# Optimization experiments

Hardware: AMD Instinct MI355X
Metric: run time of the kernel (lower is better)

## Reference

```python
"""Hybrid decoder trunk: DEPTH layers of a Griffin-style parallel-branch hybrid block.

Each layer:
  h = RMSNorm(x)
  z = h @ W_in   (single combined projection; columns partitioned among all branches and the branch gates)
  branch A: chunked causal gMLP spatial gating (chunks of 128, 4 channel groups, lower-triangular 128x128 W_s)
  branch B: conv(4) -> RG-LRU (block-diagonal gates, a_t = sigmoid(L)^(8 r_t)) times GeLU gate branch
  branch C: sliding-window (128) GQA with QK-norm, partial rotary (first 16 of 64 dims, theta 5e5), per-head sinks
  branch D: 4-head cross-attention into 256 memory tokens (QK-norm, no rotary)
  each branch -> D_MODEL via its block of W_branch; merged as sum_b sigmoid(gate_b(h)) * p_b; then W_out; residual add
  x = x + W2 relu(W1 RMSNorm(x))^2   (squared-ReLU MLP, hidden 4*D_MODEL)

Inputs: x (BATCH, SEQ, D_MODEL), mem (BATCH, 256, D_MODEL), per-layer weights stacked on a leading DEPTH axis.
Output: (BATCH, SEQ, D_MODEL).
"""
import jax, jax.numpy as jnp
from jax import lax
import numpy as np

D_MODEL = 1024
BATCH = 2
SEQ = 8192
DEPTH = 4

N_MEM = 256
EPS = 1e-6
N_BRANCH = 4
BRANCH_W = D_MODEL // 2
GM_W = BRANCH_W
GM_GROUPS = 4
GM_CHUNK = 128
LRU_W = BRANCH_W
LRU_BLOCKS = 8
LRU_CONV = 4
LRU_C = 8.0
HEAD_DIM = 64
SWA_HEADS = BRANCH_W // HEAD_DIM
SWA_KV = 2
WINDOW = 128
ROPE_THETA = 500000.0
ROT_DIM = HEAD_DIM // 4
XA_HEADS = 4
XA_DIM = BRANCH_W // XA_HEADS
D_FF = 4 * D_MODEL

IN_SIZES = [2 * GM_W, 2 * LRU_W, SWA_HEADS * HEAD_DIM, SWA_KV * HEAD_DIM, SWA_KV * HEAD_DIM,
            XA_HEADS * XA_DIM, N_BRANCH * D_MODEL]
D_IN = sum(IN_SIZES)
IN_SPLITS = [int(v) for v in np.cumsum(IN_SIZES)[:-1]]


def rmsnorm(x, g):
    xf = x.astype(jnp.float32)
    y = xf * lax.rsqrt(jnp.mean(xf * xf, axis=-1, keepdims=True) + EPS)
    return (y * g.astype(jnp.float32)).astype(x.dtype)


def rope_tables(seq):
    pos = jnp.arange(seq, dtype=jnp.float32)
    inv = ROPE_THETA ** (-jnp.arange(0, ROT_DIM, 2, dtype=jnp.float32) / ROT_DIM)
    ang = pos[:, None] * inv[None, :]
    return jnp.cos(ang), jnp.sin(ang)


def partial_rope(x, cos, sin):
    xf = x.astype(jnp.float32)
    half = ROT_DIM // 2
    x1, x2, xp = xf[..., :half], xf[..., half:ROT_DIM], xf[..., ROT_DIM:]
    c = cos[None, :, None, :]
    s = sin[None, :, None, :]
    out = jnp.concatenate([x1 * c - x2 * s, x2 * c + x1 * s, xp], axis=-1)
    return out.astype(x.dtype)


def gmlp_branch(z, v_gain, ws, bs):
    B, S, _ = z.shape
    z = jax.nn.gelu(z)
    u, v = jnp.split(z, 2, axis=-1)
    v = rmsnorm(v, v_gain)
    nc = S // GM_CHUNK
    v = v.reshape(B, nc, GM_CHUNK, GM_GROUPS, GM_W // GM_GROUPS)
    causal = jnp.tril(jnp.ones((GM_CHUNK, GM_CHUNK), dtype=bool))
    w = jnp.where(causal[None], ws, jnp.zeros_like(ws))
    s = jnp.einsum('gts,bnsgc->bntgc', w, v) + bs.T[:, :, None]
    return u * s.reshape(B, S, GM_W)


def rglru_branch(z, conv_w, conv_b, wr, br, wi, bi, lam):
    B, S, _ = z.shape
    xb, gb = jnp.split(z, 2, axis=-1)
    xp = jnp.pad(xb, ((0, 0), (LRU_CONV - 1, 0), (0, 0)))
    xc = conv_b + xp[:, 0:S] * conv_w[0]
    for k in range(1, LRU_CONV):
        xc = xc + xp[:, k:k + S] * conv_w[k]
    xh = xc.reshape(B, S, LRU_BLOCKS, LRU_W // LRU_BLOCKS)
    r_gate = jax.nn.sigmoid(jnp.einsum('bshi,hij->bshj', xh, wr).reshape(B, S, LRU_W) + br)
    i_gate = jax.nn.sigmoid(jnp.einsum('bshi,hij->bshj', xh, wi).reshape(B, S, LRU_W) + bi)
    log_a = -LRU_C * r_gate.astype(jnp.float32) * jax.nn.softplus(-lam.astype(jnp.float32))
    a = jnp.exp(log_a)
    mult = jnp.sqrt(-jnp.expm1(2.0 * log_a))
    b_in = xc.astype(jnp.float32) * i_gate.astype(jnp.float32) * mult

    def combine(lhs, rhs):
        a1, b1 = lhs
        a2, b2 = rhs
        return a1 * a2, a2 * b1 + b2

    _, h = lax.associative_scan(combine, (a, b_in), axis=1)
    return jax.nn.gelu(gb) * h.astype(gb.dtype)


def swa_branch(q, k, v, q_gain, k_gain, sinks, cos, sin):
    B, S, _ = q.shape
    G = SWA_HEADS // SWA_KV
    nb = S // WINDOW
    q = partial_rope(rmsnorm(q.reshape(B, S, SWA_HEADS, HEAD_DIM), q_gain), cos, sin)
    k = partial_rope(rmsnorm(k.reshape(B, S, SWA_KV, HEAD_DIM), k_gain), cos, sin)
    v = v.reshape(B, S, SWA_KV, HEAD_DIM)
    qb = q.reshape(B, nb, WINDOW, SWA_KV, G, HEAD_DIM)
    kb = k.reshape(B, nb, WINDOW, SWA_KV, HEAD_DIM)
    vb = v.reshape(B, nb, WINDOW, SWA_KV, HEAD_DIM)
    pad = ((0, 0), (1, 0), (0, 0), (0, 0), (0, 0))
    kk = jnp.concatenate([jnp.pad(kb, pad)[:, :-1], kb], axis=2)
    vv = jnp.concatenate([jnp.pad(vb, pad)[:, :-1], vb], axis=2)
    scores = jnp.einsum('bnikgd,bnjkd->bnkgij', qb, kk).astype(jnp.float32) * (HEAD_DIM ** -0.5)
    qi = jnp.arange(WINDOW)[:, None]
    kj = jnp.arange(2 * WINDOW)[None, :]
    diff = qi + WINDOW - kj
    band = (diff >= 0) & (diff < WINDOW)
    first_ok = (jnp.arange(nb)[:, None, None] > 0) | (kj[None] >= WINDOW)
    valid = band[None] & first_ok
    scores = jnp.where(valid[None, :, None, None], scores, -jnp.inf)
    sink = sinks.astype(jnp.float32).reshape(SWA_KV, G)[None, None, :, :, None, None]
    m = jnp.maximum(jnp.max(scores, axis=-1, keepdims=True), sink)
    p = jnp.exp(scores - m)
    p = p / (jnp.sum(p, axis=-1, keepdims=True) + jnp.exp(sink - m))
    o = jnp.einsum('bnkgij,bnjkd->bnikgd', p.astype(vv.dtype), vv)
    return o.reshape(B, S, SWA_HEADS * HEAD_DIM)


def cross_branch(q, mem_n, w_kv, q_gain, k_gain):
    B, S, _ = q.shape
    M = mem_n.shape[1]
    q = rmsnorm(q.reshape(B, S, XA_HEADS, XA_DIM), q_gain)
    k, v = jnp.split(mem_n @ w_kv, 2, axis=-1)
    k = rmsnorm(k.reshape(B, M, XA_HEADS, XA_DIM), k_gain)
    v = v.reshape(B, M, XA_HEADS, XA_DIM)
    s = jnp.einsum('bshd,bmhd->bhsm', q, k).astype(jnp.float32) * (XA_DIM ** -0.5)
    p = jax.nn.softmax(s, axis=-1)
    o = jnp.einsum('bhsm,bmhd->bshd', p.astype(v.dtype), v)
    return o.reshape(B, S, XA_HEADS * XA_DIM)


def setup_inputs(seed: int = 0) -> dict:
    key = jax.random.key(seed)
    ks = jax.random.split(key, 32)
    f32 = jnp.float32
    nrm = lambda k, shape, scale: jax.random.normal(k, shape, f32) * scale
    gain = lambda k, shape: 1.0 + 0.01 * jax.random.normal(k, shape, f32)
    L = DEPTH
    a_c = jax.random.uniform(ks[12], (L, LRU_W), f32, 0.9, 0.999)
    a0 = a_c ** (1.0 / LRU_C)
    lam = jnp.log(a0) - jnp.log1p(-a0)
    return {
        "x": nrm(ks[0], (BATCH, SEQ, D_MODEL), 1.0),
        "mem": nrm(ks[1], (BATCH, N_MEM, D_MODEL), 1.0),
        "norm_mix": gain(ks[2], (L, D_MODEL)),
        "norm_mem": gain(ks[3], (L, D_MODEL)),
        "norm_mlp": gain(ks[4], (L, D_MODEL)),
        "w_in": nrm(ks[5], (L, D_MODEL, D_IN), D_MODEL ** -0.5),
        "b_gate": nrm(ks[6], (L, N_BRANCH, D_MODEL), 0.01),
        "gm_v_gain": gain(ks[7], (L, GM_W)),
        "gm_ws": nrm(ks[8], (L, GM_GROUPS, GM_CHUNK, GM_CHUNK), GM_CHUNK ** -0.5),
        "gm_bs": gain(ks[9], (L, GM_GROUPS, GM_CHUNK)),
        "lru_conv_w": nrm(ks[10], (L, LRU_CONV, LRU_W), LRU_CONV ** -0.5),
        "lru_conv_b": nrm(ks[11], (L, LRU_W), 0.01),
        "lru_wr": nrm(ks[13], (L, LRU_BLOCKS, LRU_W // LRU_BLOCKS, LRU_W // LRU_BLOCKS), (LRU_W // LRU_BLOCKS) ** -0.5),
        "lru_br": nrm(ks[14], (L, LRU_W), 0.01),
        "lru_wi": nrm(ks[15], (L, LRU_BLOCKS, LRU_W // LRU_BLOCKS, LRU_W // LRU_BLOCKS), (LRU_W // LRU_BLOCKS) ** -0.5),
        "lru_bi": nrm(ks[16], (L, LRU_W), 0.01),
        "lru_lambda": lam,
        "swa_q_gain": gain(ks[17], (L, HEAD_DIM)),
        "swa_k_gain": gain(ks[18], (L, HEAD_DIM)),
        "swa_sinks": nrm(ks[19], (L, SWA_HEADS), 0.5),
        "w_mem_kv": nrm(ks[20], (L, D_MODEL, 2 * XA_HEADS * XA_DIM), D_MODEL ** -0.5),
        "xa_q_gain": gain(ks[21], (L, XA_DIM)),
        "xa_k_gain": gain(ks[22], (L, XA_DIM)),
        "w_branch": nrm(ks[23], (L, N_BRANCH, BRANCH_W, D_MODEL), BRANCH_W ** -0.5),
        "w_out": nrm(ks[24], (L, D_MODEL, D_MODEL), D_MODEL ** -0.5),
        "w_ff1": nrm(ks[25], (L, D_MODEL, D_FF), D_MODEL ** -0.5),
        "w_ff2": nrm(ks[26], (L, D_FF, D_MODEL), D_FF ** -0.5),
    }


def reference(x, mem, norm_mix, norm_mem, norm_mlp, w_in, b_gate, gm_v_gain, gm_ws, gm_bs,
              lru_conv_w, lru_conv_b, lru_wr, lru_br, lru_wi, lru_bi, lru_lambda,
              swa_q_gain, swa_k_gain, swa_sinks, w_mem_kv, xa_q_gain, xa_k_gain,
              w_branch, w_out, w_ff1, w_ff2):
    B, S, D = x.shape
    cos, sin = rope_tables(S)
    for l in range(DEPTH):
        h = rmsnorm(x, norm_mix[l])
        z = h @ w_in[l]
        z_gm, z_lru, q_s, k_s, v_s, q_x, z_gate = jnp.split(z, IN_SPLITS, axis=-1)
        mem_n = rmsnorm(mem, norm_mem[l])
        o_gm = gmlp_branch(z_gm, gm_v_gain[l], gm_ws[l], gm_bs[l])
        o_lru = rglru_branch(z_lru, lru_conv_w[l], lru_conv_b[l], lru_wr[l], lru_br[l],
                             lru_wi[l], lru_bi[l], lru_lambda[l])
        o_swa = swa_branch(q_s, k_s, v_s, swa_q_gain[l], swa_k_gain[l], swa_sinks[l], cos, sin)
        o_xa = cross_branch(q_x, mem_n, w_mem_kv[l], xa_q_gain[l], xa_k_gain[l])
        o = jnp.stack([o_gm, o_lru, o_swa, o_xa], axis=2)
        p = jnp.einsum('bsnc,ncd->bsnd', o, w_branch[l])
        g = jax.nn.sigmoid(z_gate.reshape(B, S, N_BRANCH, D) + b_gate[l])
        x = x + jnp.sum(g * p, axis=2) @ w_out[l]
        h = rmsnorm(x, norm_mlp[l])
        x = x + jnp.square(jax.nn.relu(h @ w_ff1[l])) @ w_ff2[l]
    return x
```

## Files before the change

### kernel.hip

```cpp
#include <hip/hip_runtime.h>
#include <hip/hip_cooperative_groups.h>
#include <cstdio>
#include <cstdint>
namespace cg = cooperative_groups;

#define LAS __attribute__((address_space(3)))
#define GAS __attribute__((address_space(1)))
typedef unsigned short bf16_t;
typedef short bf16x8 __attribute__((ext_vector_type(8)));
typedef float f32x4 __attribute__((ext_vector_type(4)));
typedef unsigned u32x4 __attribute__((ext_vector_type(4)));
typedef unsigned u32x2 __attribute__((ext_vector_type(2)));

constexpr int M = 16384, D = 1024, DIN = 7424, NZA = 3328, NZG = 4096, FF = 4096, DEPTH = 4, NO = 2048;
constexpr float EPS = 1e-6f;
constexpr size_t MiB = 1u << 20;
constexpr size_t WS_CTL = 0, CTL_ZERO_BYTES = 64 * 1024;
constexpr size_t WS_WIN = 2 * MiB, WS_WBR = 17 * MiB, WS_WOUT = 21 * MiB, WS_WFF1 = 23 * MiB, WS_WFF2 = 31 * MiB, WS_WKV = 39 * MiB;
constexpr size_t WS_MEMN = 47 * MiB, WS_MEMKV = 48 * MiB, WS_SSQ = 52 * MiB, WS_CARRY = 53 * MiB, WS_XB = 54 * MiB;
constexpr size_t WS_ZA = 86 * MiB, WS_S = 86 * MiB, WS_MB = 150 * MiB, WS_ZG = 190 * MiB, WS_O = 318 * MiB, WS_LY = 382 * MiB, WS_LP = 414 * MiB, WS_MEMK = 446 * MiB, WS_MEMVT = 448 * MiB, WS_SPL = 450 * MiB, WS_END = 451 * MiB;
static_assert(WS_ZA + (size_t)M * NZA * 2 <= WS_ZG && WS_MB + (size_t)M * D * 2 <= WS_ZG && WS_WIN + (size_t)DIN * D * 2 <= WS_WBR, "ws map");

constexpr int LDS_BYTES = 147456, MISC_OFF = LDS_BYTES - 256;

__device__ __forceinline__ float bf2f(bf16_t h) { return __uint_as_float((unsigned)h << 16); }
__device__ __forceinline__ unsigned f2bf(float f) { unsigned u = __float_as_uint(f); return (u + 0x7fffu + ((u >> 16) & 1u)) >> 16; }
__device__ __forceinline__ unsigned pk2(float lo, float hi) { return f2bf(lo) | (f2bf(hi) << 16); }
__device__ __forceinline__ unsigned cvt_pk_bf16(float lo, float hi) { unsigned r; asm volatile("v_cvt_pk_bf16_f32 %0, %1, %2" : "=v"(r) : "v"(lo), "v"(hi)); return r; }
#define UNPACK8(VV, f, o) do { (f)[(o) + 0] = __uint_as_float((VV)[0] << 16); (f)[(o) + 1] = __uint_as_float((VV)[0] & 0xffff0000u); (f)[(o) + 2] = __uint_as_float((VV)[1] << 16); (f)[(o) + 3] = __uint_as_float((VV)[1] & 0xffff0000u); \
    (f)[(o) + 4] = __uint_as_float((VV)[2] << 16); (f)[(o) + 5] = __uint_as_float((VV)[2] & 0xffff0000u); (f)[(o) + 6] = __uint_as_float((VV)[3] << 16); (f)[(o) + 7] = __uint_as_float((VV)[3] & 0xffff0000u); } while (0)
#define PACK8(f, o) ((u32x4){pk2((f)[(o) + 0], (f)[(o) + 1]), pk2((f)[(o) + 2], (f)[(o) + 3]), pk2((f)[(o) + 4], (f)[(o) + 5]), pk2((f)[(o) + 6], (f)[(o) + 7])})
__device__ __forceinline__ float gelu_t(float x) { const float u = 0.7978845608028654f * (x + 0.044715f * x * x * x); return x * __builtin_amdgcn_rcpf(1.f + __expf(-2.f * u)); }
__device__ __forceinline__ float sigmoid_f(float x) { return __builtin_amdgcn_rcpf(1.f + __expf(-x)); }
__device__ __forceinline__ float row_rstd(const float* ssq, int row) {
    const f32x4* p = (const f32x4*)(ssq + (size_t)row * 16);
    const f32x4 a = p[0], b = p[1], c = p[2], d = p[3];
    const float s = (((a.x + a.y) + (a.z + a.w)) + ((b.x + b.y) + (b.z + b.w))) + (((c.x + c.y) + (c.z + c.w)) + ((d.x + d.y) + (d.z + d.w)));
    return rsqrtf(s * (1.f / 1024.f) + EPS);
}
#define LDS_WAIT() asm volatile("s_waitcnt lgkmcnt(0)" ::: "memory")
__device__ __forceinline__ int opaque_tid() { int t = threadIdx.x; asm volatile("" : "+v"(t)); return t; }

namespace pg8 {
constexpr int BM = 256, BK = 64, HALF = 128, HTB = HALF * BK * 2, STAGE_BYTES = 8 * HTB, NXCD = 8, WGM = 8;
__host__ __device__ __forceinline__ int lds_byte(int r, int c) { const int st = (r >> 4) * 2 + (c >> 5), rr = r & 15, cc = c & 31, ob = rr * 64 + cc * 2; return st * 1024 + (ob ^ (((ob >> 9) & 1) << 5)); }
__host__ __device__ __forceinline__ void stage_rc(int b, int& R, int& C) { const int st = b / 1024, sb = b % 1024, swz = sb ^ (((sb >> 9) & 1) << 5); R = (st >> 1) * 16 + swz / 64; C = (st & 1) * 32 + (swz % 64) / 2; }
__host__ __device__ __forceinline__ int perm32(int rho) { const int n = rho >> 4, i = rho & 15; return 8 * (i >> 2) + 4 * n + (i & 3); }

struct Unit { int pm, pn, b; };
struct Gemm { const bf16_t* A; const bf16_t* Bt; };

struct SchedStd {
    int nM, nN, nwg, G, c; size_t as, bs;
    __device__ void init(int M_, int N_, int G_, int c_, int lda, int ldb) { nM = M_ / BM; nN = N_ / BM; nwg = nM * nN; G = G_; c = c_; as = (size_t)BM * lda * 2; bs = (size_t)BM * ldb * 2; }
    __device__ bool tile(long L, Unit& u) const {
        if (L >= nwg) return false;
        int wgid = (int)L; { const int q = nwg / NXCD, r = nwg % NXCD, xcd = wgid % NXCD, off = wgid / NXCD; wgid = (xcd < r ? xcd * (q + 1) : r * (q + 1) + (xcd - r) * q) + off; }
        const int nig = WGM * nN, gid = wgid / nig, fm = gid * WGM, gsz = (nM - fm) < WGM ? (nM - fm) : WGM;
        u.pm = fm + ((wgid % nig) % gsz); u.pn = (wgid % nig) / gsz; u.b = 0; return true;
    }
    __device__ bool next(int i, Unit& u) const { return tile((long)i * G + c, u); }
    __device__ size_t aoff(const Unit& u) const { return (size_t)u.pm * as; }
    __device__ size_t boff(const Unit& u) const { return (size_t)u.pn * bs; }
};
struct SchedMerge {
    SchedStd t;
    __device__ bool next(int i, Unit& u) const { if (!t.tile((long)(i >> 2) * t.G + t.c, u)) return false; u.b = i & 3; return true; }
    __device__ size_t aoff(const Unit& u) const { return (size_t)u.pm * t.as + (size_t)u.b * 1024; }
    __device__ size_t boff(const Unit& u) const { return (size_t)u.pn * t.bs + (size_t)u.b * 1024; }
};
struct SchedKV {
    int c;
    __device__ bool next(int i, Unit& u) const { if (i > 0 || c >= 32) return false; u.b = c >> 3; u.pm = (c & 7) >> 2; u.pn = c & 3; return true; }
    __device__ size_t aoff(const Unit& u) const { return (size_t)u.pm * 256 * 1024 * 2; }
    __device__ size_t boff(const Unit& u) const { return ((size_t)u.b * 1024 + (size_t)u.pn * 256) * 1024 * 2; }
};

struct EpiZ {
    static constexpr bool PERM = true, KEEPS = false;
    bf16_t* za; bf16_t* zg; const float* ssq; const float* bgate;
    __device__ __forceinline__ void operator()(const f32x4 (&acc)[2][2][4][2], const Unit& u, int wr, int wc, int fr, int fq) const {
        const int row0 = u.pm * BM + wr * 64 + fr, pn = u.pn;
        bf16_t* base; int ldc, colt, mode;
        if (pn < 13) { base = za; ldc = NZA; colt = pn * 256; mode = (pn < 4 || pn == 6 || pn == 7) ? 1 : 0; }
        else { base = zg; ldc = NZG; colt = (pn - 13) * 256; mode = 2; }
        const int col0 = colt + wc * 32 + 8 * fq;
        f32x4 bv[2][2];
#pragma unroll
        for (int bj = 0; bj < 2; ++bj)
#pragma unroll
            for (int n = 0; n < 2; ++n) bv[bj][n] = (mode == 2) ? *(const f32x4*)(bgate + col0 + bj * HALF + 4 * n) : (f32x4){0.f, 0.f, 0.f, 0.f};
#pragma unroll
        for (int ai = 0; ai < 2; ++ai)
#pragma unroll
            for (int m = 0; m < 4; ++m) {
                const int row = row0 + ai * HALF + m * 16; const float rs = row_rstd(ssq, row);
                bf16_t* rowp = base + (size_t)row * ldc + col0;
#pragma unroll
                for (int bj = 0; bj < 2; ++bj) {
                    f32x4 v0 = acc[ai][bj][m][0] * rs, v1 = acc[ai][bj][m][1] * rs;
                    if (mode == 1) {
#pragma unroll
                        for (int e = 0; e < 4; ++e) { v0[e] = gelu_t(v0[e]); v1[e] = gelu_t(v1[e]); }
                    } else if (mode == 2) {
                        v0 = v0 + bv[bj][0]; v1 = v1 + bv[bj][1];
#pragma unroll
                        for (int e = 0; e < 4; ++e) { v0[e] = sigmoid_f(v0[e]); v1[e] = sigmoid_f(v1[e]); }
                    }
                    u32x4 w; w.x = cvt_pk_bf16(v0[0], v0[1]); w.y = cvt_pk_bf16(v0[2], v0[3]); w.z = cvt_pk_bf16(v1[0], v1[1]); w.w = cvt_pk_bf16(v1[2], v1[3]);
                    *(u32x4*)(rowp + bj * HALF) = w;
                }
                asm volatile("" ::: "memory");
            }
    }
};
struct EpiFF1 {
    static constexpr bool PERM = true, KEEPS = false;
    bf16_t* f; const float* ssq;
    __device__ __forceinline__ void operator()(const f32x4 (&acc)[2][2][4][2], const Unit& u, int wr, int wc, int fr, int fq) const {
        const int row0 = u.pm * BM + wr * 64 + fr, col0 = u.pn * BM + wc * 32 + 8 * fq;
#pragma unroll
        for (int ai = 0; ai < 2; ++ai)
#pragma unroll
            for (int m = 0; m < 4; ++m) {
                const int row = row0 + ai * HALF + m * 16; const float rs = row_rstd(ssq, row);
                bf16_t* rowp = f + (size_t)row * FF + col0;
#pragma unroll
                for (int bj = 0; bj < 2; ++bj) {
                    f32x4 v0 = acc[ai][bj][m][0] * rs, v1 = acc[ai][bj][m][1] * rs;
#pragma unroll
                    for (int e = 0; e < 4; ++e) { const float a = fmaxf(v0[e], 0.f), b = fmaxf(v1[e], 0.f); v0[e] = a * a; v1[e] = b * b; }
                    u32x4 w; w.x = cvt_pk_bf16(v0[0], v0[1]); w.y = cvt_pk_bf16(v0[2], v0[3]); w.z = cvt_pk_bf16(v1[0], v1[1]); w.w = cvt_pk_bf16(v1[2], v1[3]);
                    *(u32x4*)(rowp + bj * HALF) = w;
                }
                asm volatile("" ::: "memory");
            }
    }
};
struct EpiRes {
    static constexpr bool PERM = true, KEEPS = false;
    float* x; bf16_t* xb; float* ssq;
    __device__ __forceinline__ void operator()(const f32x4 (&acc)[2][2][4][2], const Unit& u, int wr, int wc, int fr, int fq) const {
        const int row0 = u.pm * BM + wr * 64 + fr, col0 = u.pn * BM + wc * 32 + 8 * fq;
#pragma unroll
        for (int ai = 0; ai < 2; ++ai)
#pragma unroll
            for (int m = 0; m < 4; ++m) {
                const int row = row0 + ai * HALF + m * 16; float ss = 0.f;
#pragma unroll
                for (int bj = 0; bj < 2; ++bj) {
                    float* xp = x + (size_t)row * D + col0 + bj * HALF;
                    const f32x4 v0 = *(const f32x4*)xp + acc[ai][bj][m][0], v1 = *(const f32x4*)(xp + 4) + acc[ai][bj][m][1];
                    *(f32x4*)xp = v0; *(f32x4*)(xp + 4) = v1;
                    ss += (v0[0] * v0[0] + v0[1] * v0[1]) + (v0[2] * v0[2] + v0[3] * v0[3]) + (v1[0] * v1[0] + v1[1] * v1[1]) + (v1[2] * v1[2] + v1[3] * v1[3]);
                    u32x4 w; w.x = cvt_pk_bf16(v0[0], v0[1]); w.y = cvt_pk_bf16(v0[2], v0[3]); w.z = cvt_pk_bf16(v1[0], v1[1]); w.w = cvt_pk_bf16(v1[2], v1[3]);
                    *(u32x4*)(xb + (size_t)row * D + col0 + bj * HALF) = w;
                }
                ss += __shfl_xor(ss, 16); ss += __shfl_xor(ss, 32);
                if (fq == 0) ssq[(size_t)row * 16 + u.pn * 4 + wc] = ss;
                asm volatile("" ::: "memory");
            }
    }
};
struct EpiMerge {
    static constexpr bool PERM = true, KEEPS = true;
    const bf16_t* zg; bf16_t* mb;
    __device__ __forceinline__ bool merge(f32x4 (&acc)[2][2][4][2], const Unit& u, int wr, int wc, int fr, int fq) const {
        const int row0 = u.pm * BM + wr * 64 + fr, col0 = u.pn * BM + wc * 32 + 8 * fq, b = u.b;
#pragma unroll
        for (int ai = 0; ai < 2; ++ai)
#pragma unroll
            for (int m = 0; m < 4; ++m) {
                const int row = row0 + ai * HALF + m * 16;
#pragma unroll
                for (int bj = 0; bj < 2; ++bj) {
                    const int col = col0 + bj * HALF;
                    const u32x4 gw = *(const u32x4*)(zg + (size_t)row * NZG + b * 1024 + col);
                    float g[8]; UNPACK8(gw, g, 0);
#pragma unroll
                    for (int e = 0; e < 8; ++e) g[e] = fmaxf(g[e], 1e-20f);
                    if (b < 3) {
                        const u32x4 gn = *(const u32x4*)(zg + (size_t)row * NZG + (b + 1) * 1024 + col);
                        float h[8]; UNPACK8(gn, h, 0);
#pragma unroll
                        for (int e = 0; e < 8; ++e) g[e] *= __builtin_amdgcn_rcpf(fmaxf(h[e], 1e-20f));
                    }
#pragma unroll
                    for (int e = 0; e < 4; ++e) { acc[ai][bj][m][0][e] *= g[e]; acc[ai][bj][m][1][e] *= g[4 + e]; }
                    if (b == 3) { const f32x4 v0 = acc[ai][bj][m][0], v1 = acc[ai][bj][m][1];
                        u32x4 w; w.x = cvt_pk_bf16(v0[0], v0[1]); w.y = cvt_pk_bf16(v0[2], v0[3]); w.z = cvt_pk_bf16(v1[0], v1[1]); w.w = cvt_pk_bf16(v1[2], v1[3]);
                        *(u32x4*)(mb + (size_t)row * D + col) = w; }
                }
                asm volatile("" ::: "memory");
            }
        return b < 3;
    }
};
struct EpiKV {
    static constexpr bool PERM = true, KEEPS = false;
    bf16_t* out;
    __device__ __forceinline__ void operator()(const f32x4 (&acc)[2][2][4][2], const Unit& u, int wr, int wc, int fr, int fq) const {
        const int row0 = u.pm * BM + wr * 64 + fr, col0 = u.pn * BM + wc * 32 + 8 * fq;
        bf16_t* base = out + (size_t)u.b * 512 * 1024;
#pragma unroll
        for (int ai = 0; ai < 2; ++ai)
#pragma unroll
            for (int m = 0; m < 4; ++m) {
                const int row = row0 + ai * HALF + m * 16;
#pragma unroll
                for (int bj = 0; bj < 2; ++bj) {
                    const f32x4 v0 = acc[ai][bj][m][0], v1 = acc[ai][bj][m][1];
                    u32x4 w; w.x = cvt_pk_bf16(v0[0], v0[1]); w.y = cvt_pk_bf16(v0[2], v0[3]); w.z = cvt_pk_bf16(v1[0], v1[1]); w.w = cvt_pk_bf16(v1[2], v1[3]);
                    *(u32x4*)(base + (size_t)row * 1024 + col0 + bj * HALF) = w;
                }
            }
    }
};

template <class Epi, class Sched, bool ALIGN_EPI, int LDA, int LDB, int KK>
__device__ __forceinline__ void gemm_phase(LAS unsigned char* lds, const Gemm g, const Sched& S, const Epi& E) {
    const int tid = opaque_tid(), wid = __builtin_amdgcn_readfirstlane(tid >> 6), lane = tid & 63, wr = wid >> 2, wc = wid & 3, fr = lane & 15, fq = lane >> 4;
    constexpr int nt = KK / BK;
    unsigned voffA[2], voffB[2];
#pragma unroll
    for (int i = 0; i < 2; ++i) { int R, C; stage_rc(tid * 16 + i * 8192, R, C); const int Rb = Epi::PERM ? ((R & ~31) + perm32(R & 31)) : R;
        voffA[i] = (unsigned)(R * LDA + C) * 2u; voffB[i] = (unsigned)(Rb * LDB + C) * 2u; }
    constexpr size_t kstep = (size_t)(BK * 2);
    constexpr size_t hstepA = (size_t)HALF * LDA * 2, hstepB = (size_t)HALF * LDB * 2;
    const unsigned ldsw = (unsigned)wid * 1024u;
    const int aoff = lds_byte(wr * 64 + fr, fq * 8), boff = lds_byte(wc * 32 + fr, fq * 8);
#define PG8_SA(b, h) (((b) * 2 + (h)) * HTB)
#define PG8_SB(b, h) ((4 + (b) * 2 + (h)) * HTB)
#define PG8_STAGE(bufoff, gbase, voff) do { _Pragma("unroll") for (int _i = 0; _i < 2; ++_i) \
        __builtin_amdgcn_global_load_lds((const unsigned*)((const char*)(gbase) + (voff)[_i]), (LAS unsigned*)(lds + (bufoff) + ldsw + _i * 8192), 16, 0, 0); } while (0)
#define PG8_LDA(dst, b, h) do { _Pragma("unroll") for (int m = 0; m < 4; ++m) _Pragma("unroll") for (int k = 0; k < 2; ++k) dst[m][k] = *(const LAS bf16x8*)(lds + PG8_SA(b, h) + aoff + m * 2048 + k * 1024); } while (0)
#define PG8_LDB(dst, b, h) do { _Pragma("unroll") for (int n = 0; n < 2; ++n) _Pragma("unroll") for (int k = 0; k < 2; ++k) dst[n][k] = *(const LAS bf16x8*)(lds + PG8_SB(b, h) + boff + n * 2048 + k * 1024); } while (0)
#define PG8_MMA(ai, bj, At, Bt) do { __builtin_amdgcn_s_setprio(1); _Pragma("unroll") for (int m = 0; m < 4; ++m) _Pragma("unroll") for (int n = 0; n < 2; ++n) _Pragma("unroll") for (int k = 0; k < 2; ++k) \
        acc[ai][bj][m][n] = __builtin_amdgcn_mfma_f32_16x16x32_bf16(Bt[n][k], At[m][k], acc[ai][bj][m][n], 0, 0, 0); __builtin_amdgcn_s_setprio(0); } while (0)
#define PG8_WAIT_V(n) asm volatile("s_waitcnt vmcnt(" #n ")" ::: "memory")
#define PG8_WAIT_L(n) asm volatile("s_waitcnt lgkmcnt(" #n ")" ::: "memory")
#define PG8_BAR __builtin_amdgcn_s_barrier()
#define PG8_SCHED __builtin_amdgcn_sched_barrier(0)
    Unit cur, nxt; int ui = 0;
    if (!S.next(0, cur)) return;
    f32x4 acc[2][2][4][2];
#pragma unroll
    for (int a = 0; a < 2; ++a)
#pragma unroll
        for (int b = 0; b < 2; ++b)
#pragma unroll
            for (int m = 0; m < 4; ++m)
#pragma unroll
                for (int n = 0; n < 2; ++n) acc[a][b][m][n] = (f32x4){0.f, 0.f, 0.f, 0.f};
    bf16x8 At[4][2], B0[2][2], B1[2][2];
    const char* gA = (const char*)g.A; const char* gB = (const char*)g.Bt;
    asm volatile("" : "+s"(gA), "+s"(gB));
    const char* cA = gA + S.aoff(cur); const char* cB = gB + S.boff(cur);
    PG8_STAGE(PG8_SB(0, 0), cB, voffB); PG8_STAGE(PG8_SB(0, 1), cB + hstepB, voffB); PG8_STAGE(PG8_SA(0, 0), cA, voffA); PG8_STAGE(PG8_SA(0, 1), cA + hstepA, voffA);
    if (wr == 1) PG8_BAR;
    PG8_WAIT_V(2); PG8_BAR;
    PG8_STAGE(PG8_SB(1, 0), cB + kstep, voffB); PG8_STAGE(PG8_SA(1, 0), cA + kstep, voffA); PG8_STAGE(PG8_SB(1, 1), cB + hstepB + kstep, voffB);
    PG8_WAIT_V(6); PG8_BAR;
    for (;;) {
        const bool has_next = S.next(ui + 1, nxt);
        const char* nA = has_next ? gA + S.aoff(nxt) : cA; const char* nB = has_next ? gB + S.boff(nxt) : cB;
        for (int t = 0; t < nt; t += 2) {
            const bool last = (t == nt - 2);
            const char* a1 = cA + (size_t)(t + 1) * kstep;
            const char* a2 = last ? nA : cA + (size_t)(t + 2) * kstep; const char* b2 = last ? nB : cB + (size_t)(t + 2) * kstep;
            const char* a3 = a2 + kstep; const char* b3 = b2 + kstep;
            PG8_LDB(B0, 0, 0); PG8_LDB(B1, 0, 1); PG8_SCHED; PG8_LDA(At, 0, 0); PG8_STAGE(PG8_SA(1, 1), a1 + hstepA, voffA);
            PG8_WAIT_V(8); PG8_WAIT_L(0); PG8_BAR; PG8_MMA(0, 0, At, B0); PG8_MMA(0, 1, At, B1); PG8_BAR; PG8_SCHED;
            PG8_LDA(At, 0, 1); PG8_STAGE(PG8_SB(0, 0), b2, voffB); PG8_STAGE(PG8_SB(0, 1), b2 + hstepB, voffB); PG8_STAGE(PG8_SA(0, 0), a2, voffA);
            PG8_WAIT_V(8); PG8_WAIT_L(0); PG8_BAR; PG8_MMA(1, 0, At, B0); PG8_MMA(1, 1, At, B1); PG8_BAR; PG8_SCHED;
            PG8_LDB(B0, 1, 0); PG8_LDB(B1, 1, 1); PG8_SCHED; PG8_LDA(At, 1, 0); PG8_STAGE(PG8_SA(0, 1), a2 + hstepA, voffA);
            PG8_WAIT_V(8); PG8_WAIT_L(0); PG8_BAR; PG8_MMA(0, 0, At, B0); PG8_MMA(0, 1, At, B1); PG8_BAR; PG8_SCHED;
            PG8_LDA(At, 1, 1); PG8_STAGE(PG8_SB(1, 0), b3, voffB); PG8_STAGE(PG8_SB(1, 1), b3 + hstepB, voffB); PG8_STAGE(PG8_SA(1, 0), a3, voffA);
            PG8_WAIT_V(8); PG8_WAIT_L(0); PG8_BAR; PG8_MMA(1, 0, At, B0); PG8_MMA(1, 1, At, B1); PG8_BAR; PG8_SCHED;
        }
        if constexpr (ALIGN_EPI) { if (wr == 0) PG8_BAR; }
        bool keep = false;
        if constexpr (Epi::KEEPS) keep = E.merge(acc, cur, wr, wc, fr, fq); else E(acc, cur, wr, wc, fr, fq);
        if (!has_next) break;
        if (!keep)
#pragma unroll
        for (int a = 0; a < 2; ++a)
#pragma unroll
            for (int b = 0; b < 2; ++b)
#pragma unroll
                for (int m = 0; m < 4; ++m)
#pragma unroll
                    for (int n = 0; n < 2; ++n) acc[a][b][m][n] = (f32x4){0.f, 0.f, 0.f, 0.f};
        cur = nxt; cA = nA; cB = nB; ++ui;
        if constexpr (ALIGN_EPI) { if (wr == 1) PG8_BAR; }
    }
    PG8_WAIT_V(0);
    if constexpr (!ALIGN_EPI) { if (wr == 0) PG8_BAR; }
    PG8_BAR;
#undef PG8_SA
#undef PG8_SB
#undef PG8_STAGE
#undef PG8_LDA
#undef PG8_LDB
#undef PG8_MMA
#undef PG8_WAIT_V
#undef PG8_WAIT_L
#undef PG8_BAR
#undef PG8_SCHED
}
}

#define XB_TMO      128
#define XB_XCNT(j)  (256  + 64 * (j))
#define XB_XSUB(j)  (1280 + 64 * (j))
#define XB_XGEN(j)  (2304 + 64 * (j))
#define XB_TOP      3328
#define XB_TOPGEN   3392
#define XCD_BAR_WORDS 3456
#define XB_SPIN_CAP (1u << 23)
__device__ __forceinline__ unsigned xb_ld(unsigned* p)              { return __hip_atomic_load(p, __ATOMIC_RELAXED, __HIP_MEMORY_SCOPE_AGENT); }
__device__ __forceinline__ unsigned xb_add(unsigned* p, unsigned v) { return __hip_atomic_fetch_add(p, v, __ATOMIC_RELAXED, __HIP_MEMORY_SCOPE_AGENT); }
__device__ __forceinline__ unsigned xb_xcc_id() { return (unsigned)__builtin_amdgcn_s_getreg((3 << 11) | 20) & 0xFu; }
#define XB_SPIN(cond, bar) do { unsigned _sp = 0; while (cond) { __builtin_amdgcn_s_sleep(1); \
    if ((++_sp & 255u) == 0u) { if (xb_ld(&(bar)[XB_TMO])) break; if (_sp > XB_SPIN_CAP) { atomicAdd(&(bar)[XB_TMO], 1u); break; } } } } while (0)
struct XcdBarrier { unsigned* bar; unsigned x; volatile LAS unsigned* st; };
__device__ __forceinline__ XcdBarrier xcd_barrier_post(unsigned* bar, volatile LAS unsigned* st) {
    XcdBarrier b; b.bar = bar; b.x = xb_xcc_id(); b.st = st;
    if (threadIdx.x == 0) (void)xb_add(&bar[XB_XCNT(b.x)], 1u);
    return b;
}
__device__ __forceinline__ void xcd_barrier_complete(unsigned* bar, unsigned x, unsigned& nloc, unsigned& nx) {
    const unsigned G = gridDim.x * gridDim.y * gridDim.z;
    unsigned sum, cnt, mine, sp = 0u;
    for (;;) {
        sum = 0u; cnt = 0u; mine = 0u;
#pragma unroll
        for (unsigned j = 0; j < 16; ++j) { const unsigned c = xb_ld(&bar[XB_XCNT(j)]); sum += c; cnt += (c > 0u) ? 1u : 0u; mine = (j == x) ? c : mine; }
        if (sum == G) break;
        __builtin_amdgcn_s_sleep(1);
        if ((++sp & 255u) == 0u) { if (xb_ld(&bar[XB_TMO])) break; if (sp > XB_SPIN_CAP) { atomicAdd(&bar[XB_TMO], 1u); break; } }
    }
    nloc = mine > 0u ? mine : 1u; nx = cnt > 0u ? cnt : 1u;
}
__device__ __forceinline__ void xcd_barrier(const XcdBarrier& b) {
    asm volatile("s_waitcnt vmcnt(0)" ::: "memory");
    __syncthreads();
    if (threadIdx.x == 0) {
// ... 611 lines not shown
    const int tid = opaque_tid(), lane = tid & 63, w = __builtin_amdgcn_readfirstlane(tid >> 6), fr = lane & 15, fq = lane >> 4;
    LAS bf16_t* xcb = (LAS bf16_t*)lds;
    LAS bf16_t* wrT = xcb + 128 * 80;
    LAS bf16_t* wiT = wrT + 64 * 80;
    LAS float* xcf = (LAS float*)(lds + 40960);
    LAS float* aa = xcf + 8192;
    LAS float* bb = aa + 8192;
    LAS float* segA = bb + 8192;
    LAS float* segH = segA + 512;
    const int nb = tile & 63, row0 = tile * 128;
    {
        const int t = tid >> 2, c0 = (tid & 3) * 16, ch = hb * 64 + c0;
        float acc[16];
#pragma unroll
        for (int i = 0; i < 16; ++i) acc[i] = C.in[I_CONVB][l * 512 + ch + i];
#pragma unroll
        for (int k = 0; k < 4; ++k) {
            const int tt = t - 3 + k;
            if (nb * 128 + tt >= 0) {
                const u32x4* xp = (const u32x4*)(C.za + (size_t)(row0 + tt) * NZA + 1024 + ch);
                float f[16]; const u32x4 w0 = xp[0], w1 = xp[1]; UNPACK8(w0, f, 0); UNPACK8(w1, f, 8);
                const float* cw = C.in[I_CONVW] + (size_t)(l * 4 + k) * 512 + ch;
#pragma unroll
                for (int i = 0; i < 16; ++i) acc[i] += cw[i] * f[i];
            }
        }
#pragma unroll
        for (int i = 0; i < 4; ++i) *(LAS f32x4*)(xcf + t * 64 + c0 + 4 * i) = (f32x4){acc[4 * i], acc[4 * i + 1], acc[4 * i + 2], acc[4 * i + 3]};
        *(LAS u32x4*)(xcb + t * 80 + c0) = PACK8(acc, 0); *(LAS u32x4*)(xcb + t * 80 + c0 + 8) = PACK8(acc, 8);
        const int wi_ = tid >> 3, j0 = (tid & 7) * 8;
        const f32x4* wrp = (const f32x4*)(C.in[I_WR] + (size_t)(l * 8 + hb) * 4096 + wi_ * 64 + j0); const f32x4* wip = (const f32x4*)(C.in[I_WI] + (size_t)(l * 8 + hb) * 4096 + wi_ * 64 + j0);
        const f32x4 r0 = wrp[0], r1 = wrp[1], q0 = wip[0], q1 = wip[1];
#pragma unroll
        for (int e = 0; e < 4; ++e) { wrT[(j0 + e) * 80 + wi_] = (bf16_t)f2bf(r0[e]); wrT[(j0 + 4 + e) * 80 + wi_] = (bf16_t)f2bf(r1[e]); wiT[(j0 + e) * 80 + wi_] = (bf16_t)f2bf(q0[e]); wiT[(j0 + 4 + e) * 80 + wi_] = (bf16_t)f2bf(q1[e]); }
    }
    __syncthreads();
    {
        bf16x8 xf[2];
#pragma unroll
        for (int ks = 0; ks < 2; ++ks) xf[ks] = *(const LAS bf16x8*)(xcb + (16 * w + fr) * 80 + 32 * ks + 8 * fq);
#pragma unroll
        for (int jb = 0; jb < 4; ++jb) {
            f32x4 ar = (f32x4){0.f, 0.f, 0.f, 0.f}, ai = (f32x4){0.f, 0.f, 0.f, 0.f};
#pragma unroll
            for (int ks = 0; ks < 2; ++ks) { const bf16x8 wf = *(const LAS bf16x8*)(wrT + (jb * 16 + fr) * 80 + 32 * ks + 8 * fq); ar = MFMA16(xf[ks], wf, ar);
                const bf16x8 wf2 = *(const LAS bf16x8*)(wiT + (jb * 16 + fr) * 80 + 32 * ks + 8 * fq); ai = MFMA16(xf[ks], wf2, ai); }
            const int j = jb * 16 + fr, chj = l * 512 + hb * 64 + j;
            const float br = C.in[I_BR][chj], bi = C.in[I_BI][chj], sp8 = -8.f * C.spl[chj];
#pragma unroll
            for (int e = 0; e < 4; ++e) { const int t = 16 * w + 4 * fq + e;
                const float r = sigmoid_f(ar[e] + br), ig = sigmoid_f(ai[e] + bi);
                const float a = __expf(r * sp8); const float mult = __builtin_amdgcn_sqrtf(fmaxf(1.f - a * a, 0.f));
                aa[t * 64 + j] = a; bb[t * 64 + j] = xcf[t * 64 + j] * ig * mult; }
        }
    }
    __syncthreads();
    const int j = tid & 63, sg = tid >> 6;
    {
        float hh = 0.f, P = 1.f;
#pragma unroll 4
        for (int k = 0; k < 16; ++k) { const int t = sg * 16 + k; const float a = aa[t * 64 + j]; hh = a * hh + bb[t * 64 + j]; P *= a; aa[t * 64 + j] = P; bb[t * 64 + j] = hh; }
        segA[sg * 64 + j] = P; segH[sg * 64 + j] = hh;
    }
    __syncthreads();
    {
        float Hc = 0.f, Pc = 1.f;
        for (int s2 = 0; s2 < sg; ++s2) { const float a = segA[s2 * 64 + j]; Hc = a * Hc + segH[s2 * 64 + j]; Pc *= a; }
        const int chj = hb * 64 + j;
        float hl = 0.f, pl = 1.f;
#pragma unroll 4
        for (int k = 0; k < 16; ++k) { const int t = sg * 16 + k; hl = bb[t * 64 + j] + aa[t * 64 + j] * Hc; pl = aa[t * 64 + j] * Pc;
            const float G = bf2f(C.za[(size_t)(row0 + t) * NZA + 1536 + chj]);
            C.ly[(size_t)(row0 + t) * 512 + chj] = G * hl; C.lp[(size_t)(row0 + t) * 512 + chj] = G * pl; }
        if (sg == 7) { C.carryA[(size_t)tile * 512 + chj] = pl; C.carryH[(size_t)tile * 512 + chj] = hl; }
    }
    __syncthreads();
}

__device__ __forceinline__ void fix_item(const Ctx& C, int tile, int half) {
    const int c = opaque_tid(), b = tile >> 6, nb = tile & 63, row0 = tile * 128 + half * 64;
    float H = 0.f;
    for (int jn = 0; jn < nb; ++jn) { const size_t idx = (size_t)(b * 64 + jn) * 512 + c; H = C.carryA[idx] * H + C.carryH[idx]; }
    for (int t = 0; t < 64; ++t) { const size_t r = (size_t)(row0 + t); C.o[r * NO + 512 + c] = (bf16_t)f2bf(C.ly[r * 512 + c] + C.lp[r * 512 + c] * H); }
}

__global__ void __launch_bounds__(512, 2) fwd_megakernel(Args args) {
    extern __shared__ __attribute__((aligned(16))) unsigned char lds_raw[];
    LAS unsigned char* lds = (LAS unsigned char*)lds_raw;
    volatile LAS unsigned* MISC = (volatile LAS unsigned*)(lds + MISC_OFF);
    const int tid = threadIdx.x, lane = tid & 63, wave = __builtin_amdgcn_readfirstlane(tid >> 6);
    const int G = gridDim.x, bx = blockIdx.x;
    unsigned char* ws = args.ws;
    Ctx C;
    C.in = args.in; C.x = args.out;
    C.wt_in = (bf16_t*)(ws + WS_WIN); C.wt_br = (bf16_t*)(ws + WS_WBR); C.wt_out = (bf16_t*)(ws + WS_WOUT); C.wt_ff1 = (bf16_t*)(ws + WS_WFF1); C.wt_ff2 = (bf16_t*)(ws + WS_WFF2); C.wt_kv = (bf16_t*)(ws + WS_WKV);
    C.memn = (bf16_t*)(ws + WS_MEMN); C.memkv = (bf16_t*)(ws + WS_MEMKV); C.xb = (bf16_t*)(ws + WS_XB); C.za = (bf16_t*)(ws + WS_ZA); C.zg = (bf16_t*)(ws + WS_ZG); C.mb = (bf16_t*)(ws + WS_MB); C.o = (bf16_t*)(ws + WS_O);
    C.ssq = (float*)(ws + WS_SSQ); C.carryA = (float*)(ws + WS_CARRY); C.carryH = C.carryA + 128 * 512; C.S = (float*)(ws + WS_S); C.ly = (float*)(ws + WS_LY); C.lp = (float*)(ws + WS_LP); C.memK = (bf16_t*)(ws + WS_MEMK); C.memVt = (bf16_t*)(ws + WS_MEMVT); C.spl = (float*)(ws + WS_SPL);

    if (tid < 64) MISC[tid] = 0u;
    __syncthreads();
    XcdBarrier bar = xcd_barrier_post((unsigned*)(ws + WS_CTL), MISC + 8);
    const int gw = bx * 8 + wave, NGW = G * 8;
    LAS float* scr = (LAS float*)(lds + wave * 16384);

    for (int it = gw; it < IT_WIN + 4 * IT_WKV; it += NGW) {
        if (it < IT_WIN) conv_w(C, 0, 0, it, scr, lane);
        else { const int r = it - IT_WIN; conv_w(C, 5, r / IT_WKV, r % IT_WKV, scr, lane); }
    }
    for (int m = gw; m < M + 512; m += NGW) {
        if (m < M) {
            const f32x4* xr = (const f32x4*)(C.in[I_X] + (size_t)m * D) + lane; f32x4 v[4]; float s = 0.f;
#pragma unroll
            for (int jj = 0; jj < 4; ++jj) { v[jj] = xr[64 * jj]; s += (v[jj].x * v[jj].x + v[jj].y * v[jj].y) + (v[jj].z * v[jj].z + v[jj].w * v[jj].w); }
            s = wave_sum(s);
            f32x4* xo = (f32x4*)(C.x + (size_t)m * D) + lane; u32x2* bo = (u32x2*)(C.xb + (size_t)m * D) + lane;
#pragma unroll
            for (int jj = 0; jj < 4; ++jj) { xo[64 * jj] = v[jj]; bo[64 * jj] = (u32x2){pk2(v[jj].x, v[jj].y), pk2(v[jj].z, v[jj].w)}; }
            if (lane < 16) C.ssq[(size_t)m * 16 + lane] = (lane == 0) ? s : 0.f;
        } else {
            const int r = m - M;
            const f32x4* xr = (const f32x4*)(C.in[I_MEM] + (size_t)r * D) + lane; f32x4 v[4]; float s = 0.f;
#pragma unroll
            for (int jj = 0; jj < 4; ++jj) { v[jj] = xr[64 * jj]; s += (v[jj].x * v[jj].x + v[jj].y * v[jj].y) + (v[jj].z * v[jj].z + v[jj].w * v[jj].w); }
            s = wave_sum(s); const float rs = rsqrtf(s * (1.f / 1024.f) + EPS);
            u32x2* bo = (u32x2*)(C.memn + (size_t)r * D) + lane;
#pragma unroll
            for (int jj = 0; jj < 4; ++jj) bo[64 * jj] = (u32x2){pk2(v[jj].x * rs, v[jj].y * rs), pk2(v[jj].z * rs, v[jj].w * rs)};
        }
    }
    { const int gt = bx * 512 + tid; if (gt < DEPTH * 512) C.spl[gt] = log1pf(expf(-C.in[I_LAM][gt])); }
    __syncthreads();
    cg::this_grid().sync();
    xcd_barrier(bar);

    {
#ifndef SKIP_KV
        pg8::Gemm g{C.memn, C.wt_kv}; pg8::SchedKV S{bx}; pg8::EpiKV E{C.memkv};
        pg8::gemm_phase<pg8::EpiKV, pg8::SchedKV, true, D, D, D>(lds, g, S, E);
#endif

    }
    xcd_barrier(bar);
    kvprep_phase(C, gw, NGW, lane);

    for (int l = 0; l < DEPTH; ++l) {
        {
#ifndef SKIP_G1
            pg8::Gemm g{C.xb, C.wt_in}; pg8::SchedStd S; S.init(M, DIN, G, bx, D, D);
            pg8::EpiZ E{C.za, C.zg, C.ssq, C.in[I_BGATE] + (size_t)l * 4 * D};
            for (int rep = 0; rep < REP_G1; ++rep) pg8::gemm_phase<pg8::EpiZ, pg8::SchedStd, true, D, D, D>(lds, g, S, E);
#endif

        }
        xcd_barrier(bar);
        {
#if USE_MFMA_SWA
            for (int rep = 0; rep < REP_SWA; ++rep) for (int it = bx; it < 256; it += G) swa_item_mfma(lds, C, l, it >> 1, it & 1);
#else
            for (int it = bx; it < 1024; it += G) swa_item(lds, C, l, it >> 3, it & 7);
#endif
#if USE_MFMA_XA
            for (int rep = 0; rep < REP_XA; ++rep) for (int it = bx; it < 256; it += G) xa_pair_mfma(lds, C, l, it);
#else
            for (int it = bx; it < 512; it += G) xa_item(lds, C, l, it >> 2, it & 3);
#endif
#if USE_MFMA_GM
            for (int rep = 0; rep < REP_GM; ++rep) for (int it = bx; it < 512; it += G) gm_item_mfma(lds, C, l, it >> 2, it & 3);
#else
            for (int it = bx; it < 512; it += G) gm_item(lds, C, l, it >> 2, it & 3);
#endif
#if USE_MFMA_LRU
            for (int rep = 0; rep < REP_LRU; ++rep) for (int it = bx; it < 1024; it += G) lru_item_mfma(lds, C, l, it >> 3, it & 7);
#else
            for (int it = bx; it < 1024; it += G) lru_item(lds, C, l, it >> 3, it & 7);
#endif
            const int lane_c = opaque_tid() & 63;
            const int NC = IT_WBR + IT_WOUT + IT_WFF1 + IT_WFF2 + (l + 1 < DEPTH ? IT_WIN : 0);
            for (int rep = 0; rep < REP_CONV; ++rep) for (int it = gw; it < NC; it += NGW) {
                int r = it;
                if (r < IT_WBR) { conv_w(C, 1, l, r, scr, lane_c); continue; } r -= IT_WBR;
                if (r < IT_WOUT) { conv_w(C, 2, l, r, scr, lane_c); continue; } r -= IT_WOUT;
                if (r < IT_WFF1) { conv_w(C, 3, l, r, scr, lane_c); continue; } r -= IT_WFF1;
                if (r < IT_WFF2) { conv_w(C, 4, l, r, scr, lane_c); continue; } r -= IT_WFF2;
                conv_w(C, 0, l + 1, r, scr, lane_c);
            }
            __syncthreads();
        }
        xcd_barrier(bar);
        for (int rep = 0; rep < REP_FIX; ++rep) for (int it = bx; it < 256; it += G) fix_item(C, it >> 1, it & 1);
        for (int rep = 0; rep < REP_BAR; ++rep) xcd_barrier(bar);
        {
#ifndef SKIP_G2
            pg8::Gemm g{C.o, C.wt_br}; pg8::SchedMerge S; S.t.init(M, D, G, bx, NO, NO);
            pg8::EpiMerge E{C.zg, C.mb};
            for (int rep = 0; rep < REP_G2; ++rep) pg8::gemm_phase<pg8::EpiMerge, pg8::SchedMerge, true, NO, NO, 512>(lds, g, S, E);
#endif

        }
        xcd_barrier(bar);
        {
#ifndef SKIP_G3
            pg8::Gemm g{C.mb, C.wt_out}; pg8::SchedStd S; S.init(M, D, G, bx, D, D);
            pg8::EpiRes E{C.x, C.xb, C.ssq};
            pg8::gemm_phase<pg8::EpiRes, pg8::SchedStd, true, D, D, D>(lds, g, S, E);
#endif

        }
        xcd_barrier(bar);
        {
#ifndef SKIP_G4
            pg8::Gemm g{C.xb, C.wt_ff1}; pg8::SchedStd S; S.init(M, FF, G, bx, D, D);
            pg8::EpiFF1 E{C.zg, C.ssq};
            for (int rep = 0; rep < REP_G4; ++rep) pg8::gemm_phase<pg8::EpiFF1, pg8::SchedStd, true, D, D, D>(lds, g, S, E);
#endif

        }
        xcd_barrier(bar);
        {
#ifndef SKIP_G5
            pg8::Gemm g{C.zg, C.wt_ff2}; pg8::SchedStd S; S.init(M, D, G, bx, FF, FF);
            pg8::EpiRes E{C.x, C.xb, C.ssq};
            pg8::gemm_phase<pg8::EpiRes, pg8::SchedStd, true, FF, FF, FF>(lds, g, S, E);
#endif

        }
        if (l + 1 < DEPTH) xcd_barrier(bar);
    }
}

extern "C" void kernel_launch(void* const* d_in, const int* in_sizes, int n_in, void* d_out, int out_size, void* d_ws, size_t ws_size, hipStream_t stream) {
    static int grid = 0;
    if (grid == 0) {
        if (n_in != 27 || out_size != M * D || ws_size < WS_END) { fprintf(stderr, "kernel_launch: unexpected shapes: n_in %d out %d ws %zu (need %zu)\n", n_in, out_size, ws_size, (size_t)WS_END); grid = -1; return; }
        int dev = 0, cus = 0, per_cu = 0;
        hipGetDevice(&dev); hipDeviceGetAttribute(&cus, hipDeviceAttributeMultiprocessorCount, dev);
        if (hipFuncSetAttribute((const void*)fwd_megakernel, hipFuncAttributeMaxDynamicSharedMemorySize, LDS_BYTES) != hipSuccess) { fprintf(stderr, "kernel_launch: hipFuncSetAttribute failed\n"); grid = -1; return; }
        if (hipOccupancyMaxActiveBlocksPerMultiprocessor(&per_cu, (const void*)fwd_megakernel, 512, LDS_BYTES) != hipSuccess || per_cu < 1) { fprintf(stderr, "kernel_launch: occupancy query says %d\n", per_cu); per_cu = 1; }
        (void)hipGetLastError();
        grid = cus;
        if (grid != 256) fprintf(stderr, "kernel_launch: note: %d CUs\n", grid);
    }
    if (grid < 0) return;
    hipMemsetAsync((char*)d_ws + WS_CTL, 0, CTL_ZERO_BYTES, stream);
    Args a{};
    for (int i = 0; i < 27; ++i) a.in[i] = (const float*)d_in[i];
    a.out = (float*)d_out; a.ws = (unsigned char*)d_ws;
    void* kargs[] = {&a};
    hipError_t e = hipLaunchCooperativeKernel((const void*)fwd_megakernel, dim3(grid), dim3(512), kargs, LDS_BYTES, stream);
    if (e != hipSuccess) fprintf(stderr, "kernel_launch: cooperative launch failed: %s\n", hipGetErrorString(e));
}
```

Before: 4.112 ms.

## Hoist epilogue global loads and move weight conversion into the input-GEMM phase

```diff
diff --git a/kernel.hip b/kernel.hip
--- a/kernel.hip
+++ b/kernel.hip
@@ -91,10 +91,14 @@
 #pragma unroll
             for (int n = 0; n < 2; ++n) bv[bj][n] = (mode == 2) ? *(const f32x4*)(bgate + col0 + bj * HALF + 4 * n) : (f32x4){0.f, 0.f, 0.f, 0.f};
 #pragma unroll
-        for (int ai = 0; ai < 2; ++ai)
+        for (int ai = 0; ai < 2; ++ai) {
+            float rsm[4];
+#pragma unroll
+            for (int m = 0; m < 4; ++m) rsm[m] = row_rstd(ssq, row0 + ai * HALF + m * 16);
+            asm volatile("" ::: "memory");
 #pragma unroll
             for (int m = 0; m < 4; ++m) {
-                const int row = row0 + ai * HALF + m * 16; const float rs = row_rstd(ssq, row);
+                const int row = row0 + ai * HALF + m * 16; const float rs = rsm[m];
                 bf16_t* rowp = base + (size_t)row * ldc + col0;
 #pragma unroll
                 for (int bj = 0; bj < 2; ++bj) {
@@ -110,8 +114,9 @@
                     u32x4 w; w.x = cvt_pk_bf16(v0[0], v0[1]); w.y = cvt_pk_bf16(v0[2], v0[3]); w.z = cvt_pk_bf16(v1[0], v1[1]); w.w = cvt_pk_bf16(v1[2], v1[3]);
                     *(u32x4*)(rowp + bj * HALF) = w;
                 }
-                asm volatile("" ::: "memory");
             }
+            asm volatile("" ::: "memory");
+        }
     }
 };
 struct EpiFF1 {
@@ -120,10 +125,14 @@
     __device__ __forceinline__ void operator()(const f32x4 (&acc)[2][2][4][2], const Unit& u, int wr, int wc, int fr, int fq) const {
         const int row0 = u.pm * BM + wr * 64 + fr, col0 = u.pn * BM + wc * 32 + 8 * fq;
 #pragma unroll
-        for (int ai = 0; ai < 2; ++ai)
+        for (int ai = 0; ai < 2; ++ai) {
+            float rsm[4];
+#pragma unroll
+            for (int m = 0; m < 4; ++m) rsm[m] = row_rstd(ssq, row0 + ai * HALF + m * 16);
+            asm volatile("" ::: "memory");
 #pragma unroll
             for (int m = 0; m < 4; ++m) {
-                const int row = row0 + ai * HALF + m * 16; const float rs = row_rstd(ssq, row);
+                const int row = row0 + ai * HALF + m * 16; const float rs = rsm[m];
                 bf16_t* rowp = f + (size_t)row * FF + col0;
 #pragma unroll
                 for (int bj = 0; bj < 2; ++bj) {
@@ -133,8 +142,9 @@
                     u32x4 w; w.x = cvt_pk_bf16(v0[0], v0[1]); w.y = cvt_pk_bf16(v0[2], v0[3]); w.z = cvt_pk_bf16(v1[0], v1[1]); w.w = cvt_pk_bf16(v1[2], v1[3]);
                     *(u32x4*)(rowp + bj * HALF) = w;
                 }
-                asm volatile("" ::: "memory");
             }
+            asm volatile("" ::: "memory");
+        }
     }
 };
 struct EpiRes {
@@ -143,14 +153,20 @@
     __device__ __forceinline__ void operator()(const f32x4 (&acc)[2][2][4][2], const Unit& u, int wr, int wc, int fr, int fq) const {
         const int row0 = u.pm * BM + wr * 64 + fr, col0 = u.pn * BM + wc * 32 + 8 * fq;
 #pragma unroll
-        for (int ai = 0; ai < 2; ++ai)
+        for (int ai = 0; ai < 2; ++ai) {
+            f32x4 xo[4][2][2];
+#pragma unroll
+            for (int m = 0; m < 4; ++m)
+#pragma unroll
+                for (int bj = 0; bj < 2; ++bj) { const float* xp = x + (size_t)(row0 + ai * HALF + m * 16) * D + col0 + bj * HALF; xo[m][bj][0] = *(const f32x4*)xp; xo[m][bj][1] = *(const f32x4*)(xp + 4); }
+            asm volatile("" ::: "memory");
 #pragma unroll
             for (int m = 0; m < 4; ++m) {
                 const int row = row0 + ai * HALF + m * 16; float ss = 0.f;
 #pragma unroll
                 for (int bj = 0; bj < 2; ++bj) {
                     float* xp = x + (size_t)row * D + col0 + bj * HALF;
-                    const f32x4 v0 = *(const f32x4*)xp + acc[ai][bj][m][0], v1 = *(const f32x4*)(xp + 4) + acc[ai][bj][m][1];
+                    const f32x4 v0 = xo[m][bj][0] + acc[ai][bj][m][0], v1 = xo[m][bj][1] + acc[ai][bj][m][1];
                     *(f32x4*)xp = v0; *(f32x4*)(xp + 4) = v1;
                     ss += (v0[0] * v0[0] + v0[1] * v0[1]) + (v0[2] * v0[2] + v0[3] * v0[3]) + (v1[0] * v1[0] + v1[1] * v1[1]) + (v1[2] * v1[2] + v1[3] * v1[3]);
                     u32x4 w; w.x = cvt_pk_bf16(v0[0], v0[1]); w.y = cvt_pk_bf16(v0[2], v0[3]); w.z = cvt_pk_bf16(v1[0], v1[1]); w.w = cvt_pk_bf16(v1[2], v1[3]);
@@ -158,30 +174,35 @@
                 }
                 ss += __shfl_xor(ss, 16); ss += __shfl_xor(ss, 32);
                 if (fq == 0) ssq[(size_t)row * 16 + u.pn * 4 + wc] = ss;
-                asm volatile("" ::: "memory");
             }
+            asm volatile("" ::: "memory");
+        }
     }
 };
 struct EpiMerge {
     static constexpr bool PERM = true, KEEPS = true;
     const bf16_t* zg; bf16_t* mb;
     __device__ __forceinline__ bool merge(f32x4 (&acc)[2][2][4][2], const Unit& u, int wr, int wc, int fr, int fq) const {
-        const int row0 = u.pm * BM + wr * 64 + fr, col0 = u.pn * BM + wc * 32 + 8 * fq, b = u.b;
-#pragma unroll
-        for (int ai = 0; ai < 2; ++ai)
+        const int row0 = u.pm * BM + wr * 64 + fr, col0 = u.pn * BM + wc * 32 + 8 * fq, b = u.b, bn = b < 3 ? b + 1 : b;
+#pragma unroll
+        for (int ai = 0; ai < 2; ++ai) {
+            u32x4 ga[4][2], gb[4][2];
+#pragma unroll
+            for (int m = 0; m < 4; ++m)
+#pragma unroll
+                for (int bj = 0; bj < 2; ++bj) { const bf16_t* gp = zg + (size_t)(row0 + ai * HALF + m * 16) * NZG + col0 + bj * HALF; ga[m][bj] = *(const u32x4*)(gp + b * 1024); gb[m][bj] = *(const u32x4*)(gp + bn * 1024); }
+            asm volatile("" ::: "memory");
 #pragma unroll
             for (int m = 0; m < 4; ++m) {
                 const int row = row0 + ai * HALF + m * 16;
 #pragma unroll
                 for (int bj = 0; bj < 2; ++bj) {
                     const int col = col0 + bj * HALF;
-                    const u32x4 gw = *(const u32x4*)(zg + (size_t)row * NZG + b * 1024 + col);
-                    float g[8]; UNPACK8(gw, g, 0);
+                    float g[8]; UNPACK8(ga[m][bj], g, 0);
 #pragma unroll
                     for (int e = 0; e < 8; ++e) g[e] = fmaxf(g[e], 1e-20f);
                     if (b < 3) {
-                        const u32x4 gn = *(const u32x4*)(zg + (size_t)row * NZG + (b + 1) * 1024 + col);
-                        float h[8]; UNPACK8(gn, h, 0);
+                        float h[8]; UNPACK8(gb[m][bj], h, 0);
 #pragma unroll
                         for (int e = 0; e < 8; ++e) g[e] *= __builtin_amdgcn_rcpf(fmaxf(h[e], 1e-20f));
                     }
@@ -191,8 +212,9 @@
                         u32x4 w; w.x = cvt_pk_bf16(v0[0], v0[1]); w.y = cvt_pk_bf16(v0[2], v0[3]); w.z = cvt_pk_bf16(v1[0], v1[1]); w.w = cvt_pk_bf16(v1[2], v1[3]);
                         *(u32x4*)(mb + (size_t)row * D + col) = w; }
                 }
-                asm volatile("" ::: "memory");
             }
+            asm volatile("" ::: "memory");
+        }
         return b < 3;
     }
 };
@@ -1110,6 +1132,17 @@
 #endif
 
         }
+        if (G == 256 && bx >= 64) {
+            const int lane_c = opaque_tid() & 63;
+            const int cw = (bx - 64) * 8 + wave, NCW = (G - 64) * 8;
+            for (int it = cw; it < IT_WBR + IT_WOUT + IT_WFF1 + IT_WFF2; it += NCW) {
+                int r = it;
+                if (r < IT_WBR) { conv_w(C, 1, l, r, scr, lane_c); continue; } r -= IT_WBR;
+                if (r < IT_WOUT) { conv_w(C, 2, l, r, scr, lane_c); continue; } r -= IT_WOUT;
+                if (r < IT_WFF1) { conv_w(C, 3, l, r, scr, lane_c); continue; } r -= IT_WFF1;
+                conv_w(C, 4, l, r, scr, lane_c);
+            }
+        }
         xcd_barrier(bar);
         {
 #if USE_MFMA_SWA
@@ -1133,8 +1166,9 @@
             for (int it = bx; it < 1024; it += G) lru_item(lds, C, l, it >> 3, it & 7);
 #endif
             const int lane_c = opaque_tid() & 63;
+            const int NC0 = (G == 256) ? 0 : IT_WBR + IT_WOUT + IT_WFF1 + IT_WFF2;
             const int NC = IT_WBR + IT_WOUT + IT_WFF1 + IT_WFF2 + (l + 1 < DEPTH ? IT_WIN : 0);
-            for (int rep = 0; rep < REP_CONV; ++rep) for (int it = gw; it < NC; it += NGW) {
+            for (int rep = 0; rep < REP_CONV; ++rep) for (int it = gw + (IT_WBR + IT_WOUT + IT_WFF1 + IT_WFF2 - NC0); it < NC; it += NGW) {
                 int r = it;
                 if (r < IT_WBR) { conv_w(C, 1, l, r, scr, lane_c); continue; } r -= IT_WBR;
                 if (r < IT_WOUT) { conv_w(C, 2, l, r, scr, lane_c); continue; } r -= IT_WOUT;
```

After: 4.069 ms. No clear change (-1.0%).
